# Kernel tuning notes

Hardware: AMD Instinct MI355X
Metric: run time of the kernel (lower is better)

The kernel has to match this reference:

```python
import math
import jax
import jax.numpy as jnp
from jax import lax

D_MODEL = 1024
BATCH = 8
SEQ = 2048
DEPTH = 2

N_BRANCH = 4
MIX_W = D_MODEL // 2
RMS_EPS = 1e-6
HG_DK = 128
HG_HEADS = MIX_W // HG_DK
HG_DV = MIX_W // HG_HEADS
HG_CHUNK = 64
HG_TINY = 1e-30
RW_HEAD = 64
RW_HEADS = MIX_W // RW_HEAD
RW_DECAY_LORA = 64
RW_A_LORA = 64
RW_V_LORA = 32
RW_G_LORA = 128
RW_LN_EPS = 64e-5
S5_GROUP = 16
S5_GROUPS = MIX_W // S5_GROUP
S5_STATE = 64
MB_HEADDIM = 64
MB_HEADS = MIX_W // MB_HEADDIM
MB_GROUPS = 2
MB_STATE = 128
MB_CONV = 4
MB_CHUNK = 128
FF_HIDDEN = -(-8 * D_MODEL // (3 * 256)) * 256
GATE_COLS = N_BRANCH * D_MODEL
HG_COLS = 4 * MIX_W
RW_COLS = 3 * MIX_W + RW_DECAY_LORA + RW_A_LORA + RW_G_LORA
S5_COLS = MIX_W
MB_XBC = MIX_W + 2 * MB_GROUPS * MB_STATE
MB_COLS = MIX_W + MB_XBC + MB_HEADS
IN_COLS = GATE_COLS + HG_COLS + RW_COLS + S5_COLS + MB_COLS


def rmsnorm(x, w):
    xf = x.astype(jnp.float32)
    y = xf * lax.rsqrt(jnp.mean(xf * xf, axis=-1, keepdims=True) + RMS_EPS)
    return (y * w.astype(jnp.float32)).astype(x.dtype)


def causal_shift(z):
    return jnp.pad(z, ((0, 0), (1, 0), (0, 0)))[:, :-1]


def segsum_exp(a):
    T = a.shape[-1]
    rep = jnp.broadcast_to(a[..., :, None], a.shape + (T,))
    strict = jnp.tril(jnp.ones((T, T), dtype=bool), -1)
    cs = jnp.cumsum(jnp.where(strict, rep, 0.0), axis=-2)
    return jnp.where(jnp.tril(jnp.ones((T, T), dtype=bool)), jnp.exp(cs), 0.0)


def hgrn2_mixer(z, lower_bound, norm_w):
    bsz, seq, _ = z.shape
    nc = seq // HG_CHUNK
    q, f, i, g = jnp.split(z.astype(jnp.float32), 4, axis=-1)
    lb = lower_bound.astype(jnp.float32)
    q = jax.nn.silu(q)
    log_f = jnp.log(jnp.maximum(lb + (1.0 - lb) * jax.nn.sigmoid(f), HG_TINY))
    k = (1.0 - lb) * jax.nn.sigmoid(-f)

    def to_chunks(t):
        return t.reshape(bsz, nc, HG_CHUNK, HG_HEADS, -1).transpose(1, 0, 3, 2, 4)

    causal = jnp.tril(jnp.ones((HG_CHUNK, HG_CHUNK), dtype=bool))[None, None, :, :, None]

    def chunk_step(state, inp):
        qc, kc, vc, lfc = inp
        b = jnp.cumsum(lfc, axis=2)
        diff = b[:, :, :, None, :] - b[:, :, None, :, :]
        decay = jnp.where(causal, jnp.exp(jnp.where(causal, diff, 0.0)), 0.0)
        att = jnp.sum(qc[:, :, :, None, :] * kc[:, :, None, :, :] * decay, axis=-1)
        o = jnp.einsum('bhts,bhsv->bhtv', att, vc) + jnp.einsum('bhtk,bhkv->bhtv', qc * jnp.exp(b), state)
        b_last = b[:, :, -1:, :]
        state = (jnp.exp(b_last[:, :, 0, :])[..., None] * state
                 + jnp.einsum('bhsk,bhsv->bhkv', kc * jnp.exp(b_last - b), vc))
        return state, o

    state0 = jnp.zeros((bsz, HG_HEADS, HG_DK, HG_DV), jnp.float32)
    _, o = lax.scan(chunk_step, state0, (to_chunks(q), to_chunks(k), to_chunks(i), to_chunks(log_f)))
    o = o.transpose(1, 0, 3, 2, 4).reshape(bsz, seq, HG_HEADS, HG_DV)
    o = rmsnorm(o, norm_w.reshape(HG_HEADS, HG_DV)).reshape(bsz, seq, MIX_W)
    return (o * jax.nn.silu(g)).astype(z.dtype)


def rwkv7_recurrence(r, w, k, v, a, b):
    bsz, _, h, n = r.shape

    def step(state, inp):
        r_t, w_t, k_t, v_t, a_t, b_t = inp
        sa = jnp.einsum('bhvk,bhk->bhv', state, a_t)
        state = (state * w_t[:, :, None, :] + sa[..., None] * b_t[:, :, None, :]
                 + v_t[..., None] * k_t[:, :, None, :])
        return state, jnp.einsum('bhvk,bhk->bhv', state, r_t)

    xs = (jnp.moveaxis(r, 1, 0), jnp.moveaxis(w, 1, 0), jnp.moveaxis(k, 1, 0),
          jnp.moveaxis(v, 1, 0), jnp.moveaxis(a, 1, 0), jnp.moveaxis(b, 1, 0))
    _, y = lax.scan(step, jnp.zeros((bsz, h, n, n), jnp.float32), xs)
    return jnp.moveaxis(y, 0, 1)


def rwkv7_mixer(z, v_first, vres, mu, w0, w2, a0, a2, g2, k_k, k_a, r_k, ln_w, ln_b):
    bsz, seq, _ = z.shape
    zf = z.astype(jnp.float32)
    zs = zf + (causal_shift(zf) - zf) * mu
    r, k, v, xw, xa, xg = jnp.split(
        zs, [MIX_W, 2 * MIX_W, 3 * MIX_W, 3 * MIX_W + RW_DECAY_LORA,
             3 * MIX_W + RW_DECAY_LORA + RW_A_LORA], axis=-1)
    w_log = -jax.nn.softplus(-(w0 + jnp.tanh(xw) @ w2)) - 0.5
    decay = jnp.exp(-jnp.exp(w_log))
    if vres is None:
        v_first = v
    else:
        v0, v1, v2 = vres
        v = v + (v_first - v) * jax.nn.sigmoid(v0 + (v @ v1) @ v2)
    a = jax.nn.sigmoid(a0 + xa @ a2)
    g = jax.nn.sigmoid(xg) @ g2

    def heads(t):
        return t.reshape(bsz, seq, RW_HEADS, RW_HEAD)

    kk = heads(k * k_k)
    kk = kk / jnp.maximum(jnp.sqrt(jnp.sum(kk * kk, axis=-1, keepdims=True)), 1e-12)
    k = heads(k * (1.0 + (a - 1.0) * k_a))
    r, vh, ah = heads(r), heads(v), heads(a)
    y = rwkv7_recurrence(r, heads(decay), k, vh, -kk, kk * ah)
    mean = jnp.mean(y, axis=-1, keepdims=True)
    var = jnp.mean(jnp.square(y - mean), axis=-1, keepdims=True)
    y = ((y - mean) * lax.rsqrt(var + RW_LN_EPS) * ln_w.reshape(RW_HEADS, RW_HEAD)
         + ln_b.reshape(RW_HEADS, RW_HEAD))
    y = y + jnp.sum(r * k * r_k, axis=-1, keepdims=True) * vh
    y = y.reshape(bsz, seq, MIX_W) * g
    return y.astype(z.dtype), v_first


def complex_affine_combine(e1, e2):
    a1r, a1i, b1r, b1i = e1
    a2r, a2i, b2r, b2i = e2
    return (a2r * a1r - a2i * a1i, a2r * a1i + a2i * a1r,
            a2r * b1r - a2i * b1i + b2r, a2r * b1i + a2i * b1r + b2i)


def s5_mixer(z, a_re, a_im, b_re, b_im, c_re, c_im, d_skip, log_dt, w_glu, b_glu):
    bsz, seq, _ = z.shape
    u = z.astype(jnp.float32)
    ug = u.reshape(bsz, seq, S5_GROUPS, S5_GROUP)
    dt = jnp.exp(log_dt)[:, None]
    mag = jnp.exp(dt * a_re)
    lam_re, lam_im = mag * jnp.cos(dt * a_im), mag * jnp.sin(dt * a_im)
    den = a_re * a_re + a_im * a_im
    coef_re = ((lam_re - 1.0) * a_re + lam_im * a_im) / den
    coef_im = (lam_im * a_re - (lam_re - 1.0) * a_im) / den
    bb_re = coef_re[..., None] * b_re - coef_im[..., None] * b_im
    bb_im = coef_re[..., None] * b_im + coef_im[..., None] * b_re
    bu_re = jnp.einsum('bsgc,gnc->bsgn', ug, bb_re)
    bu_im = jnp.einsum('bsgc,gnc->bsgn', ug, bb_im)
    elems = (jnp.broadcast_to(lam_re, bu_re.shape), jnp.broadcast_to(lam_im, bu_re.shape), bu_re, bu_im)
    _, _, h_re, h_im = lax.associative_scan(complex_affine_combine, elems, axis=1)
    y = jnp.einsum('bsgn,gcn->bsgc', h_re, c_re) - jnp.einsum('bsgn,gcn->bsgc', h_im, c_im)
    y = y.reshape(bsz, seq, MIX_W) + d_skip * u
    y = jax.nn.gelu(y)
    y = y * jax.nn.sigmoid(y @ w_glu + b_glu)
    return y.astype(z.dtype)


def ssd_chunked(x, a, b, c):
    bsz, seq, h, p = x.shape
    nc = seq // MB_CHUNK
    x = x.reshape(bsz, nc, MB_CHUNK, h, p)
    b = b.reshape(bsz, nc, MB_CHUNK, h, -1)
    c = c.reshape(bsz, nc, MB_CHUNK, h, -1)
    a = a.reshape(bsz, nc, MB_CHUNK, h).transpose(0, 3, 1, 2)
    a_cum = jnp.cumsum(a, axis=-1)
    scores = jnp.einsum('bclhn,bcshn->bhcls', c, b) * segsum_exp(a)
    y_diag = jnp.einsum('bhcls,bcshp->bclhp', scores, x)
    decay_states = jnp.exp(a_cum[..., -1:] - a_cum)
    states = jnp.einsum('bclhn,bhcl,bclhp->bchpn', b, decay_states, x)
    states = jnp.concatenate([jnp.zeros_like(states[:, :1]), states], axis=1)
    decay_chunk = segsum_exp(jnp.pad(a_cum[..., -1], ((0, 0), (0, 0), (1, 0))))
    states = jnp.einsum('bhzc,bchpn->bzhpn', decay_chunk, states)[:, :-1]
    y_off = jnp.einsum('bclhn,bchpn,bhcl->bclhp', c, states, jnp.exp(a_cum))
    return (y_diag + y_off).reshape(bsz, seq, h, p)


def mamba2_mixer(z, conv_w, conv_b, dt_bias, a_log, d_skip, norm_w):
    bsz, seq, _ = z.shape
    zf = z.astype(jnp.float32)
    gate, xbc, dt_raw = jnp.split(zf, [MIX_W, MIX_W + MB_XBC], axis=-1)
    xp = jnp.pad(xbc, ((0, 0), (MB_CONV - 1, 0), (0, 0)))
    conv = conv_b
    for j in range(MB_CONV):
        conv = conv + xp[:, j:j + seq] * conv_w[j]
    xbc = jax.nn.silu(conv)
    xs, bm, cm = jnp.split(xbc, [MIX_W, MIX_W + MB_GROUPS * MB_STATE], axis=-1)
    rep = MB_HEADS // MB_GROUPS
    bm = jnp.repeat(bm.reshape(bsz, seq, MB_GROUPS, MB_STATE), rep, axis=2)
    cm = jnp.repeat(cm.reshape(bsz, seq, MB_GROUPS, MB_STATE), rep, axis=2)
    xs = xs.reshape(bsz, seq, MB_HEADS, MB_HEADDIM)
    dt = jax.nn.softplus(dt_raw + dt_bias)
    a = -jnp.exp(a_log.astype(jnp.float32))
    y = ssd_chunked(xs * dt[..., None], a * dt, bm, cm) + d_skip[:, None] * xs
    y = rmsnorm(y.reshape(bsz, seq, MIX_W) * jax.nn.silu(gate), norm_w)
    return y.astype(z.dtype)


def swiglu(h, w_in, w_out):
    gate, up = jnp.split(h @ w_in, 2, axis=-1)
    return (jax.nn.silu(gate) * up) @ w_out


def setup_inputs(seed: int = 0) -> dict:
    key = jax.random.key(seed)
    keys = jax.random.split(key, 48)
    counter = [0]

    def nk():
        counter[0] += 1
        return keys[counter[0] - 1]

    def nrm(shape, scale):
        return scale * jax.random.normal(nk(), shape, jnp.float32)

    def unif(shape, lo, hi):
        return jax.random.uniform(nk(), shape, jnp.float32, lo, hi)

    L = DEPTH
    Lv = DEPTH - 1
# ... rest of the reference not shown
```

## Files before the change

kernel.hip:

```cpp
#include <hip/hip_runtime.h>
#include <hip/hip_cooperative_groups.h>
#include <cstdio>
#include <cstdint>
namespace cg = cooperative_groups;

#ifndef COOP
#define COOP 1
#endif

#define LAS __attribute__((address_space(3)))
typedef unsigned short bf16_t;
typedef __attribute__((ext_vector_type(8))) short bf16x8;
typedef __attribute__((ext_vector_type(4))) float f32x4;
typedef __attribute__((ext_vector_type(4))) unsigned u32x4;

constexpr int T_TOK = 16384, SEQ = 2048, DM = 1024;
constexpr int IN_COLS = 9992, NZ = 5896, ZS = 5904;
constexpr int ZHG = 0, ZRW = 2048, ZS5 = 3840, ZMB = 4352;
constexpr int FFH = 2816;
constexpr int NPH_LAYER = 10, NPHASES = 21;

constexpr size_t OFF_WTIN   = 0;
constexpr size_t OFF_WTGATE = OFF_WTIN + (size_t)5896 * 1024 * 2;
constexpr size_t OFF_WTBR   = OFF_WTGATE + (size_t)4096 * 1024 * 2;
// ... 60 lines not shown
__device__ __forceinline__ float quad_sum(float x) {
  x += __builtin_bit_cast(float, __builtin_amdgcn_update_dpp(0, __builtin_bit_cast(int, x), 0xB1, 0xF, 0xF, true));
  x += __builtin_bit_cast(float, __builtin_amdgcn_update_dpp(0, __builtin_bit_cast(int, x), 0x4E, 0xF, 0xF, true));
  return x;
}
__device__ __forceinline__ float oct_sum(float x) {
  x = quad_sum(x);
  x += __builtin_bit_cast(float, __builtin_amdgcn_update_dpp(0, __builtin_bit_cast(int, x), 0x141, 0xF, 0xF, true));
  return x;
}
__device__ __forceinline__ float sum16(float x) {
  x += __shfl_xor(x, 1); x += __shfl_xor(x, 2); x += __shfl_xor(x, 4); x += __shfl_xor(x, 8);
  return x;
}
__device__ __forceinline__ float sum64(float x) {
  x = sum16(x); x += __shfl_xor(x, 16); x += __shfl_xor(x, 32);
  return x;
}

__device__ __forceinline__ int opaque_tid() {
  int t = threadIdx.x;
  asm volatile("" : "+v"(t));
  return t;
}

template <int BN>
__device__ __forceinline__ void gemm_mainloop(f32x4 (&acc)[4][BN / 32], const bf16_t* A, int lda, int m0,
                                              const bf16_t* Bt, int ldb, int n0, int nmax, int K, char* smem, const int tid) {
  const int lane = tid & 63, wid = tid >> 6, wm = wid >> 1, wn = wid & 1;
  const int q = tid & 7, r0 = tid >> 3;
  unsigned offA[4], offB[BN / 32];
#pragma unroll
  for (int i = 0; i < 4; ++i) offA[i] = ((unsigned)(m0 + r0 + 32 * i) * (unsigned)lda + (unsigned)q * 8u) * 2u;
#pragma unroll
  for (int i = 0; i < BN / 32; ++i) {
    int row = n0 + r0 + 32 * i;
    row = row < nmax ? row : nmax;
    offB[i] = ((unsigned)row * (unsigned)ldb + (unsigned)q * 8u) * 2u;
  }
  const unsigned sto = (unsigned)r0 * 128u + (unsigned)((q ^ ((r0 >> 1) & 7)) << 4);
  unsigned aoff[4], boff[BN / 32];
#pragma unroll
  for (int mi = 0; mi < 4; ++mi) {
    int row = wm * 64 + mi * 16 + (lane & 15);
    aoff[mi] = (unsigned)row * 128u + (unsigned)(((lane >> 4) ^ ((row >> 1) & 7)) << 4);
  }
#pragma unroll
  for (int ni = 0; ni < BN / 32; ++ni) {
    int row = wn * (BN / 2) + ni * 16 + (lane & 15);
    boff[ni] = (unsigned)row * 128u + (unsigned)(((lane >> 4) ^ ((row >> 1) & 7)) << 4);
  }
  const char* Ab = reinterpret_cast<const char*>(A);
  const char* Bb = reinterpret_cast<const char*>(Bt);
  const int nk = K >> 6;
  constexpr bool WIDE = (BN == 128);
  u32x4 Ra0, Ra1, Ra2, Ra3, Rb0, Rb1, Rb2, Rb3;
  u32x4 Qa0, Qa1, Qa2, Qa3, Qb0, Qb1, Qb2, Qb3;
#define GLOAD(P, TILE)                                                         \
  {                                                                            \
    const char* Ak_ = Ab + (size_t)(TILE) * 128;                               \
    const char* Bk_ = Bb + (size_t)(TILE) * 128;                               \
    P##a0 = *reinterpret_cast<const u32x4*>(Ak_ + offA[0]);                    \
    P##a1 = *reinterpret_cast<const u32x4*>(Ak_ + offA[1]);                    \
    P##a2 = *reinterpret_cast<const u32x4*>(Ak_ + offA[2]);                    \
    P##a3 = *reinterpret_cast<const u32x4*>(Ak_ + offA[3]);                    \
    P##b0 = *reinterpret_cast<const u32x4*>(Bk_ + offB[0]);                    \
    P##b1 = *reinterpret_cast<const u32x4*>(Bk_ + offB[1]);                    \
    if (WIDE) {                                                                \
      P##b2 = *reinterpret_cast<const u32x4*>(Bk_ + offB[BN / 32 - 2]);        \
      P##b3 = *reinterpret_cast<const u32x4*>(Bk_ + offB[BN / 32 - 1]);        \
    }                                                                          \
  }
#define SSTORE(P, BUF)                                                         \
  {                                                                            \
    char* ad_ = smem + (BUF) * 16384 + sto;                                    \
    char* bd_ = smem + 32768 + (BUF) * (BN * 128) + sto;                       \
    *reinterpret_cast<u32x4*>(ad_) = P##a0;                                    \
    *reinterpret_cast<u32x4*>(ad_ + 4096) = P##a1;                             \
    *reinterpret_cast<u32x4*>(ad_ + 8192) = P##a2;                             \
    *reinterpret_cast<u32x4*>(ad_ + 12288) = P##a3;                            \
    *reinterpret_cast<u32x4*>(bd_) = P##b0;                                    \
    *reinterpret_cast<u32x4*>(bd_ + 4096) = P##b1;                             \
    if (WIDE) {                                                                \
      *reinterpret_cast<u32x4*>(bd_ + 8192) = P##b2;                           \
      *reinterpret_cast<u32x4*>(bd_ + 12288) = P##b3;                          \
    }                                                                          \
  }
#define COMPUTE(BUF)                                                           \
  {                                                                            \
    const char* a_s = smem + (BUF) * 16384;                                    \
    const char* b_s = smem + 32768 + (BUF) * (BN * 128);                       \
    _Pragma("unroll") for (int ks = 0; ks < 2; ++ks) {                         \
      bf16x8 af[4], bfr[BN / 32];                                              \
      _Pragma("unroll") for (int mi = 0; mi < 4; ++mi)                         \
          af[mi] = *reinterpret_cast<const bf16x8*>(a_s + (aoff[mi] ^ (ks * 64)));       \
      _Pragma("unroll") for (int ni = 0; ni < BN / 32; ++ni)                   \
          bfr[ni] = *reinterpret_cast<const bf16x8*>(b_s + (boff[ni] ^ (ks * 64)));      \
      _Pragma("unroll") for (int mi = 0; mi < 4; ++mi)                         \
        _Pragma("unroll") for (int ni = 0; ni < BN / 32; ++ni)                 \
          acc[mi][ni] = __builtin_amdgcn_mfma_f32_16x16x32_bf16(bfr[ni], af[mi], acc[mi][ni], 0, 0, 0); \
    }                                                                          \
  }
  if constexpr (WIDE && false) {
    GLOAD(R, 0);
    SSTORE(R, 0);
    GLOAD(R, 1);
    if (nk > 2) GLOAD(Q, 2);
    __syncthreads();
#pragma unroll 1
    for (int kt = 0; kt < nk; kt += 2) {
      __builtin_amdgcn_sched_barrier(0);
      COMPUTE(0);
      __builtin_amdgcn_sched_barrier(0);
      SSTORE(R, 1);
      if (kt + 3 < nk) GLOAD(R, kt + 3);
      __syncthreads();
      __builtin_amdgcn_sched_barrier(0);
      COMPUTE(1);
      __builtin_amdgcn_sched_barrier(0);
      if (kt + 2 < nk) SSTORE(Q, 0);
      if (kt + 4 < nk) GLOAD(Q, kt + 4);
      __syncthreads();
    }
  } else {
    GLOAD(R, 0);
    SSTORE(R, 0);
    __syncthreads();
#pragma unroll 1
    for (int kt = 0; kt < nk; ++kt) {
      const int buf = kt & 1;
      const bool more = (kt + 1 < nk);
      if (more) GLOAD(R, kt + 1);
      __builtin_amdgcn_sched_barrier(0);
      COMPUTE(buf);
      __builtin_amdgcn_sched_barrier(0);
      if (more) SSTORE(R, buf ^ 1);
      __syncthreads();
    }
  }
#undef GLOAD
#undef SSTORE
#undef COMPUTE
}

template <int BN>
__device__ __forceinline__ void zero_acc(f32x4 (&acc)[4][BN / 32]) {
#pragma unroll
  for (int mi = 0; mi < 4; ++mi)
#pragma unroll
    for (int ni = 0; ni < BN / 32; ++ni) acc[mi][ni] = f32x4{0.f, 0.f, 0.f, 0.f};
}

#define RAW_BARRIER() do { asm volatile("s_waitcnt lgkmcnt(0)" ::: "memory"); __builtin_amdgcn_s_barrier(); } while (0)
__device__ __forceinline__ void gemm_mainloop_big(f32x4 (&acc)[8][4], const bf16_t* A, int lda, int m0, const bf16_t* Bt,
                                                  int ldb, int n0, int nmax, int K, char* smem, const int tid) {
  const int lane = tid & 63, wid = tid >> 6, wm = wid >> 1, wn = wid & 1;
  unsigned gA[4], gB[2];
#pragma unroll
  for (int i = 0; i < 4; ++i) {
    const int row = (wid * 4 + i) * 16 + (lane >> 2);
    const int q = (lane & 3) ^ ((row >> 2) & 3);
    gA[i] = ((unsigned)(m0 + row) * (unsigned)lda + (unsigned)q * 8u) * 2u;
  }
#pragma unroll
  for (int i = 0; i < 2; ++i) {
    const int row = (wid * 2 + i) * 16 + (lane >> 2);
    const int q = (lane & 3) ^ ((row >> 2) & 3);
    int grow = n0 + row;
    grow = grow < nmax ? grow : nmax;
    gB[i] = ((unsigned)grow * (unsigned)ldb + (unsigned)q * 8u) * 2u;
  }
  unsigned aoff[8], boff[4];
#pragma unroll
  for (int mi = 0; mi < 8; ++mi) {
    int row = wm * 128 + mi * 16 + (lane & 15);
    aoff[mi] = (unsigned)row * 64u + (unsigned)(((lane >> 4) ^ ((row >> 2) & 3)) << 4);
  }
#pragma unroll
  for (int ni = 0; ni < 4; ++ni) {
    int row = wn * 64 + ni * 16 + (lane & 15);
    boff[ni] = 16384u + (unsigned)row * 64u + (unsigned)(((lane >> 4) ^ ((row >> 2) & 3)) << 4);
  }
  const char* Ab = reinterpret_cast<const char*>(A);
  const char* Bb = reinterpret_cast<const char*>(Bt);
  const int nk = K >> 5;
  char* ldsA = smem + wid * 4096;
  char* ldsB = smem + 16384 + wid * 2048;
#define BG_GLDS(TILE, ST)                                                                                           \
  {                                                                                                                 \
    const char* Ak_ = Ab + (size_t)(TILE) * 64;                                                                     \
    const char* Bk_ = Bb + (size_t)(TILE) * 64;                                                                     \
    char* la_ = ldsA + (ST) * 24576;                                                                                \
    char* lb_ = ldsB + (ST) * 24576;                                                                                \
    __builtin_amdgcn_global_load_lds((const unsigned*)(Ak_ + gA[0]), (LAS unsigned*)(la_), 16, 0, 0);              \
    __builtin_amdgcn_global_load_lds((const unsigned*)(Ak_ + gA[1]), (LAS unsigned*)(la_ + 1024), 16, 0, 0);       \
    __builtin_amdgcn_global_load_lds((const unsigned*)(Ak_ + gA[2]), (LAS unsigned*)(la_ + 2048), 16, 0, 0);       \
    __builtin_amdgcn_global_load_lds((const unsigned*)(Ak_ + gA[3]), (LAS unsigned*)(la_ + 3072), 16, 0, 0);       \
    __builtin_amdgcn_global_load_lds((const unsigned*)(Bk_ + gB[0]), (LAS unsigned*)(lb_), 16, 0, 0);              \
    __builtin_amdgcn_global_load_lds((const unsigned*)(Bk_ + gB[1]), (LAS unsigned*)(lb_ + 1024), 16, 0, 0);       \
  }
#define BG_COMPUTE(ST)                                                                                              \
  {                                                                                                                 \
    const char* s_ = smem + (ST) * 24576;                                                                           \
    bf16x8 bfr[4], af[8];                                                                                           \
    _Pragma("unroll") for (int ni = 0; ni < 4; ++ni) bfr[ni] = *reinterpret_cast<const bf16x8*>(s_ + boff[ni]);     \
    _Pragma("unroll") for (int mi = 0; mi < 8; ++mi) af[mi] = *reinterpret_cast<const bf16x8*>(s_ + aoff[mi]);      \
    __builtin_amdgcn_sched_barrier(0);                                                                              \
    _Pragma("unroll") for (int mi = 0; mi < 8; ++mi)                                                                \
      _Pragma("unroll") for (int ni = 0; ni < 4; ++ni)                                                              \
        acc[mi][ni] = __builtin_amdgcn_mfma_f32_16x16x32_bf16(bfr[ni], af[mi], acc[mi][ni], 0, 0, 0);               \
  }
  asm volatile("s_waitcnt vmcnt(0)" ::: "memory");
  BG_GLDS(0, 0);
  BG_GLDS(1, 1);
  int st = 0;
#pragma unroll 1
  for (int kt = 0; kt < nk - 1; ++kt) {
    asm volatile("s_waitcnt vmcnt(6)" ::: "memory");
    RAW_BARRIER();
    if (kt + 2 < nk) {
      const int st2 = (st >= 1) ? st - 1 : 2;
      BG_GLDS(kt + 2, st2);
    }
    __builtin_amdgcn_sched_barrier(0);
    BG_COMPUTE(st);
    __builtin_amdgcn_sched_barrier(0);
    st = (st == 2) ? 0 : st + 1;
  }
  asm volatile("s_waitcnt vmcnt(0)" ::: "memory");
  RAW_BARRIER();
  BG_COMPUTE(st);
  RAW_BARRIER();
#undef BG_GLDS
#undef BG_COMPUTE
}

__device__ __forceinline__ void zero_acc_big(f32x4 (&acc)[8][4]) {
#pragma unroll
  for (int mi = 0; mi < 8; ++mi)
#pragma unroll
    for (int ni = 0; ni < 4; ++ni) acc[mi][ni] = f32x4{0.f, 0.f, 0.f, 0.f};
}

__device__ __forceinline__ void conv_tile(const float* src, int ld, int nlimit, int k0, int n0, bf16_t* dst, int Kd, int mode,
                                          char* smem, const int tid) {
  float* sT = reinterpret_cast<float*>(smem);
#pragma unroll
  for (int i = 0; i < 16; ++i) {
    int kk = i * 4 + (tid >> 6), nn = tid & 63;
    float v = (n0 + nn < nlimit) ? src[(size_t)(k0 + kk) * ld + n0 + nn] : 0.f;
    sT[kk * 65 + nn] = v;
  }
  __syncthreads();
  {
    int nn = tid >> 2, kq = tid & 3;
    int n = n0 + nn;
    if (n < nlimit) {
      int drow = n;
      if (mode == 1) {
        if (n < FFH) drow = (n >> 4) * 32 + (n & 15);
        else { int j = n - FFH; drow = (j >> 4) * 32 + 16 + (j & 15); }
      }
      unsigned pk[8];
#pragma unroll
      for (int j = 0; j < 8; ++j) pk[j] = pack2(sT[(kq * 16 + 2 * j) * 65 + nn], sT[(kq * 16 + 2 * j + 1) * 65 + nn]);
      uint4* d = reinterpret_cast<uint4*>(dst + (size_t)drow * Kd + k0 + kq * 16);
      d[0] = uint4{pk[0], pk[1], pk[2], pk[3]};
      d[1] = uint4{pk[4], pk[5], pk[6], pk[7]};
    }
  }
  __syncthreads();
}

__device__ __forceinline__ void rmsnorm_row_to_bf16(const float* x, const float* w, bf16_t* out, const int lane) {
  float4 v[4];
  float ss = 0.f;
#pragma unroll
  for (int i = 0; i < 4; ++i) {
    v[i] = *reinterpret_cast<const float4*>(x + i * 256 + lane * 4);
    ss += v[i].x * v[i].x + v[i].y * v[i].y + v[i].z * v[i].z + v[i].w * v[i].w;
  }
  ss = sum64(ss);
  float rstd = rsqrtf(ss * (1.f / 1024.f) + 1e-6f);
#pragma unroll
  for (int i = 0; i < 4; ++i) {
    float4 ww = *reinterpret_cast<const float4*>(w + i * 256 + lane * 4);
    uint2 o;
    o.x = pack2(v[i].x * rstd * ww.x, v[i].y * rstd * ww.y);
    o.y = pack2(v[i].z * rstd * ww.z, v[i].w * rstd * ww.w);
    *reinterpret_cast<uint2*>(out + i * 256 + lane * 4) = o;
  }
}

constexpr int CT_IN = 157 * 16, CT_BR = 512, CT_OUT = 256, CT_F1 = 88 * 16, CT_F2 = 44 * 16, CT_GLU = 64;
constexpr int CT_TOTAL = CT_IN + CT_BR + CT_OUT + CT_F1 + CT_F2 + CT_GLU;

__device__ __forceinline__ void convert_one(const Params& p, int l, int c, char* smem, const int tid) {
  char* ws = p.ws;
  if (c < CT_IN) {
    int nt = c >> 4, kt = c & 15;
    const float* src = p.in[I_W_IN] + (size_t)l * 1024 * IN_COLS;
    if (nt < 64) conv_tile(src, IN_COLS, IN_COLS, kt * 64, nt * 64, (bf16_t*)(ws + WOFF_GATE(l)), 1024, 0, smem, tid);
    else conv_tile(src + 4096, IN_COLS, IN_COLS - 4096, kt * 64, (nt - 64) * 64, (bf16_t*)(ws + OFF_WTIN), 1024, 0, smem, tid);
    return;
  }
  c -= CT_IN;
  if (c < CT_BR) {
    int kb = c >> 7, r = c & 127, nt = r >> 3, kt = r & 7;
    const float* src = p.in[I_W_BRANCH] + ((size_t)l * 4 + kb) * 512 * 1024;
    conv_tile(src, 1024, 1024, kt * 64, nt * 64, (bf16_t*)(ws + WOFF(OFF_WTBR, l)) + (size_t)kb * 1024 * 512, 512, 0, smem, tid);
    return;
  }
  c -= CT_BR;
  if (c < CT_OUT) {
    int nt = c >> 4, kt = c & 15;
    conv_tile(p.in[I_W_OUT] + (size_t)l * 1024 * 1024, 1024, 1024, kt * 64, nt * 64, (bf16_t*)(ws + WOFF(OFF_WTOUT, l)), 1024, 0, smem, tid);
    return;
  }
  c -= CT_OUT;
  if (c < CT_F1) {
    int nt = c >> 4, kt = c & 15;
    conv_tile(p.in[I_W_FFN_IN] + (size_t)l * 1024 * 5632, 5632, 5632, kt * 64, nt * 64, (bf16_t*)(ws + WOFF(OFF_WTF1, l)), 1024, 1, smem, tid);
    return;
  }
  c -= CT_F1;
  if (c < CT_F2) {
    int nt = c / 44, kt = c % 44;
    conv_tile(p.in[I_W_FFN_OUT] + (size_t)l * FFH * 1024, 1024, 1024, kt * 64, nt * 64, (bf16_t*)(ws + WOFF(OFF_WTF2, l)), FFH, 0, smem, tid);
    return;
  }
  c -= CT_F2;
  {
    int nt = c >> 3, kt = c & 7;
    conv_tile(p.in[I_S5_WGLU] + (size_t)l * 512 * 512, 512, 512, kt * 64, nt * 64, (bf16_t*)(ws + WOFF(OFF_WTGLU, l)), 512, 0, smem, tid);
  }
}

constexpr int CT_LORA = 41;
__device__ __forceinline__ void convert_lora(const Params& p, int l, int c, char* smem, const int tid) {
  char* lo = p.ws + OFF_LORA + (size_t)l * LORA_STRIDE;
  if (c < 16) { int nt = c >> 1, kt = c & 1;
    conv_tile(p.in[I_RW_G2] + (size_t)l * 128 * 512, 512, 512, kt * 64, nt * 64, (bf16_t*)(lo + LO_G2), 128, 0, smem, tid); return; }
  c -= 16;
  if (c < 8) { conv_tile(p.in[I_RW_W2] + (size_t)l * 64 * 512, 512, 512, 0, c * 64, (bf16_t*)(lo + LO_W2), 64, 0, smem, tid); return; }
  c -= 8;
  if (c < 8) { conv_tile(p.in[I_RW_A2] + (size_t)l * 64 * 512, 512, 512, 0, c * 64, (bf16_t*)(lo + LO_A2), 64, 0, smem, tid); return; }
  c -= 8;
  if (l == 0) return;
  if (c < 8) { conv_tile(p.in[I_RW_V1] + (size_t)(l - 1) * 512 * 32, 32, 32, c * 64, 0, (bf16_t*)(lo + LO_V1), 512, 0, smem, tid); return; }
  {
    const float* src = p.in[I_RW_V2] + (size_t)(l - 1) * 32 * 512;
    bf16_t* dst = (bf16_t*)(lo + LO_V2);
    for (int e = tid; e < 32 * 512; e += 256) { int ch = e >> 5, r = e & 31; dst[e] = f2bf(src[r * 512 + ch]); }
  }
}

template <int J>
__device__ __forceinline__ void lora_mfma(const char* sIn, int rowb, const bf16_t* Wt, f32x4 (&acc)[8], const int tid) {
  const int lane = tid & 63, w = tid >> 6;
#pragma unroll
  for (int i = 0; i < 8; ++i) acc[i] = f32x4{0.f, 0.f, 0.f, 0.f};
#pragma unroll
  for (int ks = 0; ks < J / 32; ++ks) {
    const bf16x8 a = *reinterpret_cast<const bf16x8*>(sIn + (lane & 15) * rowb + (ks * 32 + 8 * (lane >> 4)) * 2);
#pragma unroll
    for (int i = 0; i < 8; ++i) {
      const bf16x8 b = *reinterpret_cast<const bf16x8*>(Wt + (size_t)((w * 8 + i) * 16 + (lane & 15)) * J + ks * 32 + 8 * (lane >> 4));
      acc[i] = __builtin_amdgcn_mfma_f32_16x16x32_bf16(a, b, acc[i], 0, 0, 0);
    }
  }
}

__device__ void phase_convert_norm(const Params& p, int l, char* smem) {
  const int tid = opaque_tid();
  const int nconv = (l == 0) ? CT_TOTAL + 2 * CT_LORA : 0;
  const int ntask = nconv + T_TOK / 4;
  const float* xsrc = (l == 0) ? p.in[I_X] : p.out;
  for (int t = blockIdx.x; t < ntask; t += gridDim.x) {
    if (t < nconv) {
      if (t < CT_TOTAL) convert_one(p, l, t, smem, tid);
      else { int c = t - CT_TOTAL; convert_lora(p, c / CT_LORA, c % CT_LORA, smem, tid); __syncthreads(); }
    } else {
      int row = (t - nconv) * 4 + (tid >> 6);
      rmsnorm_row_to_bf16(xsrc + (size_t)row * DM, p.in[I_NORM_MIX] + l * DM, (bf16_t*)(p.ws + OFF_U) + (size_t)row * DM, tid & 63);
    }
  }
}
// ... 617 lines not shown
      if (kq == 0) *reinterpret_cast<float2*>(sY + t * 64 + vrow) = float2{y0, y1};
    }
    __builtin_amdgcn_sched_barrier(0);
    __syncthreads();
    {
      float4 y4 = *reinterpret_cast<const float4*>(sY + st * 64 + c4);
      float4 v4 = *reinterpret_cast<const float4*>(sV + st * 64 + c4);
      float bon = sBonus[st];
      float mean = sum16(y4.x + y4.y + y4.z + y4.w) * (1.f / 64.f);
      float dx = y4.x - mean, dy = y4.y - mean, dz = y4.z - mean, dw = y4.w - mean;
      float var = sum16(dx * dx + dy * dy + dz * dz + dw * dw) * (1.f / 64.f);
      float rs = rsqrtf(var + 64e-5f);
      float o0 = dx * rs * lnw[0] + lnb[0] + bon * v4.x;
      float o1 = dy * rs * lnw[1] + lnb[1] + bon * v4.y;
      float o2 = dz * rs * lnw[2] + lnb[2] + bon * v4.z;
      float o3 = dw * rs * lnw[3] + lnb[3] + bon * v4.w;
      uint2 o;
      o.x = pack2(o0, o1); o.y = pack2(o2, o3);
      *reinterpret_cast<uint2*>(Z + (size_t)(t0 + st) * ZS + ZRW + 1024 + ch) = o;
    }
    RW_PROCESS();
    __syncthreads();
  }
#undef RW_LOAD
#undef RW_PROCESS
}

__device__ void phase_scans(const Params& p, int l, char* smem, int scan_mask = 15) {
  for (int t = blockIdx.x; t < 256; t += gridDim.x) {
    int type = t & 3, idx = t >> 2;
    if (!((scan_mask >> type) & 1)) continue;
#ifndef SCM
#define SCM 15
#endif
    if (type == 0) { if (SCM & 1) rw_scan(p, l, idx, smem); }
    else if (type == 1) { if (SCM & 2) hg_scan(p, l, idx, smem); }
    else if (type == 2) { if (SCM & 4) mb_scan(p, l, idx, smem); }
    else { if (SCM & 8) s5_scan(p, l, idx, smem); }
    __syncthreads();
  }
  if (l + 1 < 2) {
    const int tid = opaque_tid();
    const int nb = (gridDim.x > 256) ? (int)gridDim.x - 256 : (int)gridDim.x;
    const int b0 = (gridDim.x > 256) ? (int)blockIdx.x - 256 : (int)blockIdx.x;
    if (b0 >= 0)
      for (int c = b0; c < CT_TOTAL; c += nb) convert_one(p, l + 1, c, smem, tid);
  }
}

__device__ __forceinline__ void unpack8(const uint4& v, float (&f)[8]) {
  f[0] = bf2f((bf16_t)(v.x & 0xffff)); f[1] = bf2f((bf16_t)(v.x >> 16));
  f[2] = bf2f((bf16_t)(v.y & 0xffff)); f[3] = bf2f((bf16_t)(v.y >> 16));
  f[4] = bf2f((bf16_t)(v.z & 0xffff)); f[5] = bf2f((bf16_t)(v.z >> 16));
  f[6] = bf2f((bf16_t)(v.w & 0xffff)); f[7] = bf2f((bf16_t)(v.w >> 16));
}

__device__ void phase_post(const Params& p, int l, char* smem) {
  bf16_t* Z = (bf16_t*)(p.ws + OFF_Z);
  const int tid = opaque_tid(), lane = tid & 63, wid = tid >> 6;
  constexpr int N_ROWT = T_TOK / 4, N_RWT = T_TOK / 16, N_GLU = 128 * 4, N_NORM = T_TOK / 4;
  const float* xsrc = (l == 0) ? p.in[I_X] : p.out;
  for (int t = blockIdx.x; t < N_ROWT + N_RWT + N_GLU + N_NORM; t += gridDim.x) {
    if (t < N_ROWT) {
      const int row = t * 4 + wid;
      {
        bf16_t* op = Z + (size_t)row * ZS + ZHG + 1024 + lane * 8;
        uint4 ov = *reinterpret_cast<const uint4*>(op);
        uint4 gv = *reinterpret_cast<const uint4*>(op + 512);
        float o[8], g[8];
        unpack8(ov, o); unpack8(gv, g);
        float ss = 0.f;
#pragma unroll
        for (int e = 0; e < 8; ++e) ss += o[e] * o[e];
        ss = sum16(ss);
        float rstd = rsqrtf(ss * (1.f / 128.f) + 1e-6f);
        const float* nw = p.in[I_HG_NW] + l * 512 + lane * 8;
        float r[8];
#pragma unroll
        for (int e = 0; e < 8; ++e) r[e] = o[e] * rstd * nw[e] * siluf_(g[e]);
        *reinterpret_cast<uint4*>(op) = uint4{pack2(r[0], r[1]), pack2(r[2], r[3]), pack2(r[4], r[5]), pack2(r[6], r[7])};
      }
      {
        bf16_t* op = Z + (size_t)row * ZS + ZMB + lane * 8;
        uint4 ov = *reinterpret_cast<const uint4*>(op);
        float o[8];
        unpack8(ov, o);
        float ss = 0.f;
#pragma unroll
        for (int e = 0; e < 8; ++e) ss += o[e] * o[e];
        ss = sum64(ss);
        float rstd = rsqrtf(ss * (1.f / 512.f) + 1e-6f);
        const float* nw = p.in[I_MB_NW] + l * 512 + lane * 8;
        float r[8];
#pragma unroll
        for (int e = 0; e < 8; ++e) r[e] = o[e] * rstd * nw[e];
        *reinterpret_cast<uint4*>(op) = uint4{pack2(r[0], r[1]), pack2(r[2], r[3]), pack2(r[4], r[5]), pack2(r[6], r[7])};
      }
    } else if (t < N_ROWT + N_RWT) {
      const int row0 = (t - N_ROWT) * 16;
      char* sXg = smem;
      const float* mu = p.in[I_RW_MU] + l * 1792 + 1664;
      for (int e = tid; e < 2048; e += 256) {
        int tok = e >> 7, j = e & 127;
        int row = row0 + tok, sq = row & (SEQ - 1);
        *reinterpret_cast<bf16_t*>(sXg + tok * 272 + j * 2) = f2bf(fsigmoid(rw_shift(Z, row, sq, 1664 + j, mu[j])));
      }
      __syncthreads();
      f32x4 acc[8];
      lora_mfma<128>(sXg, 272, (const bf16_t*)(p.ws + OFF_LORA + (size_t)l * LORA_STRIDE + LO_G2), acc, tid);
#pragma unroll
      for (int i = 0; i < 8; ++i)
#pragma unroll
        for (int jj = 0; jj < 4; ++jj) {
          bf16_t* yp = Z + (size_t)(row0 + (lane >> 4) * 4 + jj) * ZS + ZRW + 1024 + (wid * 8 + i) * 16 + (lane & 15);
          *yp = f2bf(bf2f(*yp) * acc[i][jj]);
        }
      __syncthreads();
    } else if (t < N_ROWT + N_RWT + N_GLU) {
      const int tt = t - N_ROWT - N_RWT, mt = tt >> 2, nt = tt & 3;
      const int wm = wid >> 1, wn = wid & 1;
      f32x4 acc[4][4];
      zero_acc<128>(acc);
      gemm_mainloop<128>(acc, Z + ZS5, ZS, mt * 128, (const bf16_t*)(p.ws + WOFF(OFF_WTGLU, l)), 512, nt * 128, 511, 512, smem, tid);
      const float* bg = p.in[I_S5_BGLU] + l * 512;
#pragma unroll
      for (int mi = 0; mi < 4; ++mi)
#pragma unroll
        for (int ni = 0; ni < 4; ++ni) {
          int col = nt * 128 + wn * 64 + ni * 16 + (lane >> 4) * 4;
          int row = mt * 128 + wm * 64 + mi * 16 + (lane & 15);
          float4 b4 = *reinterpret_cast<const float4*>(bg + col);
          uint2 yv = *reinterpret_cast<const uint2*>(Z + (size_t)row * ZS + ZS5 + col);
          float y0 = bf2f((bf16_t)(yv.x & 0xffff)), y1 = bf2f((bf16_t)(yv.x >> 16));
          float y2 = bf2f((bf16_t)(yv.y & 0xffff)), y3 = bf2f((bf16_t)(yv.y >> 16));
          uint2 o;
          o.x = pack2(y0 * sigmoidf_(acc[mi][ni][0] + b4.x), y1 * sigmoidf_(acc[mi][ni][1] + b4.y));
          o.y = pack2(y2 * sigmoidf_(acc[mi][ni][2] + b4.z), y3 * sigmoidf_(acc[mi][ni][3] + b4.w));
          *reinterpret_cast<uint2*>(Z + (size_t)row * ZS + ZMB + 1024 + col) = o;
        }
    } else {
      const int row = (t - N_ROWT - N_RWT - N_GLU) * 4 + wid;
      rmsnorm_row_to_bf16(xsrc + (size_t)row * DM, p.in[I_NORM_MIX] + l * DM, (bf16_t*)(p.ws + OFF_U) + (size_t)row * DM, tid & 63);
    }
  }
}

__device__ void phase_merge(const Params& p, int l, char* smem) {
  bf16_t* Z = (bf16_t*)(p.ws + OFF_Z);
  const bf16_t* U = (const bf16_t*)(p.ws + OFF_U);
  const bf16_t* Wg = (const bf16_t*)(p.ws + WOFF_GATE(l));
  const bf16_t* Wb = (const bf16_t*)(p.ws + WOFF(OFF_WTBR, l));
  const int tid = opaque_tid();
  const int lane = tid & 63, wid = tid >> 6, wm = wid >> 1, wn = wid & 1;
  for (int t = blockIdx.x; t < tile_count(128, 16); t += gridDim.x) {
    int mt, nt;
    if (!tile_map(t, 16, mt, nt)) continue;
    f32x4 accm[4][2];
    zero_acc<64>(accm);
    for (int kb = 0; kb < 4; ++kb) {
      f32x4 g[4][2], pr[4][2];
      zero_acc<64>(g);
      zero_acc<64>(pr);
      gemm_mainloop<64>(g, U, 1024, mt * 128, Wg + (size_t)kb * 1024 * 1024, 1024, nt * 64, 1023, 1024, smem, tid);
      const int ycol = (kb == 0) ? (ZHG + 1024) : (kb == 1) ? (ZRW + 1024) : (kb == 2) ? (ZMB + 1024) : ZMB;
      gemm_mainloop<64>(pr, Z + ycol, ZS, mt * 128, Wb + (size_t)kb * 1024 * 512, 512, nt * 64, 1023, 512, smem, tid);
#pragma unroll
      for (int mi = 0; mi < 4; ++mi)
#pragma unroll
        for (int ni = 0; ni < 2; ++ni)
#pragma unroll
          for (int j = 0; j < 4; ++j) accm[mi][ni][j] = fmaf(sigmoidf_(g[mi][ni][j]), pr[mi][ni][j], accm[mi][ni][j]);
    }
#pragma unroll
    for (int mi = 0; mi < 4; ++mi)
#pragma unroll
      for (int ni = 0; ni < 2; ++ni) {
        int col = nt * 64 + wn * 32 + ni * 16 + (lane >> 4) * 4;
        int row = mt * 128 + wm * 64 + mi * 16 + (lane & 15);
        uint2 o;
        o.x = pack2(accm[mi][ni][0], accm[mi][ni][1]);
        o.y = pack2(accm[mi][ni][2], accm[mi][ni][3]);
        *reinterpret_cast<uint2*>(Z + (size_t)row * ZS + col) = o;
      }
  }
}

__device__ void phase_resid_gemm(const Params& p, const bf16_t* A, int lda, const bf16_t* Wt, int K, const float* xold, char* smem) {
  const int tid = opaque_tid();
  const int lane = tid & 63, wid = tid >> 6, wm = wid >> 1, wn = wid & 1;
  for (int t = blockIdx.x; t < tile_count(64, 8); t += gridDim.x) {
    int mt, nt;
    if (!tile_map(t, 8, mt, nt)) continue;
    f32x4 acc[8][4];
    zero_acc_big(acc);
    gemm_mainloop_big(acc, A, lda, mt * 256, Wt, K, nt * 128, 1023, K, smem, tid);
#pragma unroll
    for (int mi = 0; mi < 8; ++mi)
#pragma unroll
      for (int ni = 0; ni < 4; ++ni) {
        int col = nt * 128 + wn * 64 + ni * 16 + (lane >> 4) * 4;
        int row = mt * 256 + wm * 128 + mi * 16 + (lane & 15);
        size_t o = (size_t)row * DM + col;
        float4 xo = *reinterpret_cast<const float4*>(xold + o);
        float4 r = float4{xo.x + acc[mi][ni][0], xo.y + acc[mi][ni][1], xo.z + acc[mi][ni][2], xo.w + acc[mi][ni][3]};
        *reinterpret_cast<float4*>(p.out + o) = r;
      }
  }
}

__device__ void phase_ffn_in(const Params& p, int l, char* smem) {
  const bf16_t* U = (const bf16_t*)(p.ws + OFF_U);
  const bf16_t* Wt = (const bf16_t*)(p.ws + WOFF(OFF_WTF1, l));
  bf16_t* H = (bf16_t*)(p.ws + OFF_Z);
  const int tid = opaque_tid();
  const int lane = tid & 63, wid = tid >> 6, wm = wid >> 1, wn = wid & 1;
  for (int t = blockIdx.x; t < tile_count(64, 44); t += gridDim.x) {
    int mt, nt;
    if (!tile_map(t, 44, mt, nt)) continue;
    f32x4 acc[8][4];
    zero_acc_big(acc);
    gemm_mainloop_big(acc, U, 1024, mt * 256, Wt, 1024, nt * 128, 5631, 1024, smem, tid);
#pragma unroll
    for (int mi = 0; mi < 8; ++mi)
#pragma unroll
      for (int q = 0; q < 2; ++q) {
        int hcol = ((nt * 128 + wn * 64 + q * 32) >> 1) + (lane >> 4) * 4;
        int row = mt * 256 + wm * 128 + mi * 16 + (lane & 15);
        uint2 o;
        o.x = pack2(fsilu(acc[mi][2 * q][0]) * acc[mi][2 * q + 1][0], fsilu(acc[mi][2 * q][1]) * acc[mi][2 * q + 1][1]);
        o.y = pack2(fsilu(acc[mi][2 * q][2]) * acc[mi][2 * q + 1][2], fsilu(acc[mi][2 * q][3]) * acc[mi][2 * q + 1][3]);
        *reinterpret_cast<uint2*>(H + (size_t)row * FFH + hcol) = o;
      }
  }
}

__device__ void phase_final(const Params& p) {
  const int tid = opaque_tid();
  const int lane = tid & 63;
  const float* w = p.in[I_NORM_FINAL];
  for (int t = blockIdx.x; t < T_TOK / 4; t += gridDim.x) {
    int row = t * 4 + (tid >> 6);
    float* x = p.out + (size_t)row * DM;
    float4 v[4];
    float ss = 0.f;
#pragma unroll
    for (int i = 0; i < 4; ++i) {
      v[i] = *reinterpret_cast<const float4*>(x + i * 256 + lane * 4);
      ss += v[i].x * v[i].x + v[i].y * v[i].y + v[i].z * v[i].z + v[i].w * v[i].w;
    }
    ss = sum64(ss);
    float rstd = rsqrtf(ss * (1.f / 1024.f) + 1e-6f);
#pragma unroll
    for (int i = 0; i < 4; ++i) {
      float4 ww = *reinterpret_cast<const float4*>(w + i * 256 + lane * 4);
      float4 o = float4{v[i].x * rstd * ww.x, v[i].y * rstd * ww.y, v[i].z * rstd * ww.z, v[i].w * rstd * ww.w};
      *reinterpret_cast<float4*>(x + i * 256 + lane * 4) = o;
    }
  }
}

template <int SUB>
__device__ __forceinline__ void run_phase(const Params& p, int l, char* smem) {
  if (SUB == 0) phase_convert_norm(p, l, smem);
  else if (SUB == 1) phase_inproj(p, smem);
  else if (SUB == 2) phase_rwprep(p, l, smem);
  else if (SUB == 3) phase_scans(p, l, smem);
  else if (SUB == 4) phase_post(p, l, smem);
  else if (SUB == 5) phase_merge(p, l, smem);
  else if (SUB == 6) phase_resid_gemm(p, (const bf16_t*)(p.ws + OFF_Z), ZS, (const bf16_t*)(p.ws + WOFF(OFF_WTOUT, l)), 1024,
                                      (l == 0) ? p.in[I_X] : p.out, smem);
  else if (SUB == 7) phase_norm_only(p, p.out, p.in[I_NORM_FFN] + l * DM);
  else if (SUB == 8) phase_ffn_in(p, l, smem);
  else if (SUB == 9) phase_resid_gemm(p, (const bf16_t*)(p.ws + OFF_Z), FFH, (const bf16_t*)(p.ws + WOFF(OFF_WTF2, l)), FFH, p.out, smem);
  else phase_final(p);
}

#ifndef PHM
#define PHM 0xFFFF
#endif
#define XB_TMO      128
#define XB_XCNT(j)  (256  + 64 * (j))
#define XB_XSUB(j)  (1280 + 64 * (j))
#define XB_XGEN(j)  (2304 + 64 * (j))
#define XB_TOP      3328
#define XB_TOPGEN   3392
#define XCD_BAR_WORDS 3456
#define XB_SPIN_CAP (1u << 18)
#define LAS __attribute__((address_space(3)))

__device__ __forceinline__ unsigned xb_ld(unsigned* p)              { return __hip_atomic_load(p, __ATOMIC_RELAXED, __HIP_MEMORY_SCOPE_AGENT); }
__device__ __forceinline__ unsigned xb_add(unsigned* p, unsigned v) { return __hip_atomic_fetch_add(p, v, __ATOMIC_RELAXED, __HIP_MEMORY_SCOPE_AGENT); }
__device__ __forceinline__ unsigned xb_xcc_id() { return (unsigned)__builtin_amdgcn_s_getreg((3 << 11) | 20) & 0xFu; }
#define XB_SPIN(cond, bar) do { unsigned _sp = 0; while (cond) { __builtin_amdgcn_s_sleep(1); \
    if ((++_sp & 255u) == 0u) { if (xb_ld(&(bar)[XB_TMO])) break; if (_sp > XB_SPIN_CAP) { atomicAdd(&(bar)[XB_TMO], 1u); break; } } } } while (0)

struct XcdBarrier {
    unsigned* bar; unsigned x;
    volatile LAS unsigned* st;
};

__device__ __forceinline__ XcdBarrier xcd_barrier_post(unsigned* bar, volatile LAS unsigned* st) {
    XcdBarrier b; b.bar = bar; b.x = xb_xcc_id(); b.st = st;
    if (threadIdx.x == 0) (void)xb_add(&bar[XB_XCNT(b.x)], 1u);
    return b;
}
__device__ __forceinline__ void xcd_barrier_complete(unsigned* bar, unsigned x, unsigned& nloc, unsigned& nx) {
    const unsigned G = gridDim.x * gridDim.y * gridDim.z;
    unsigned sum, cnt, mine, sp = 0u;
    for (;;) {
        sum = 0u; cnt = 0u; mine = 0u;
#pragma unroll
        for (unsigned j = 0; j < 16; ++j) { const unsigned c = xb_ld(&bar[XB_XCNT(j)]); sum += c; cnt += (c > 0u) ? 1u : 0u; mine = (j == x) ? c : mine; }
        if (sum == G) break;
        __builtin_amdgcn_s_sleep(1);
        if ((++sp & 255u) == 0u) { if (xb_ld(&bar[XB_TMO])) break; if (sp > XB_SPIN_CAP) { atomicAdd(&bar[XB_TMO], 1u); break; } }
    }
    nloc = mine > 0u ? mine : 1u; nx = cnt > 0u ? cnt : 1u;
}

__device__ __forceinline__ void xcd_barrier(const XcdBarrier& b) {
    asm volatile("s_waitcnt vmcnt(0)" ::: "memory");
    __syncthreads();
    if (threadIdx.x == 0) {
        unsigned* bar = b.bar;
        __builtin_amdgcn_s_waitcnt(0);
        unsigned nloc = b.st[0], nx = b.st[1];
        if (nloc == 0u) { xcd_barrier_complete(bar, b.x, nloc, nx); b.st[0] = nloc; b.st[1] = nx; }
        const unsigned old = xb_add(&bar[XB_XSUB(b.x)], 1u);
        const unsigned gen = old / nloc;
        if (old + 1u == (gen + 1u) * nloc) {
// ... 117 lines not shown
```

Before: 4.724 ms.

## Widen merge-phase tiles to 128x128 and route through global_load_lds mainloop

Generalizes the big global_load_lds GEMM mainloop into a template over the M tile height and uses it, with 128 rows, in the branch-merge phase. Merge tiles grow from 128x64 to 128x128, halving the tile count. The gate and projection GEMMs now run one after another through a single accumulator, with the sigmoid gates packed to bf16 in registers between them. This aims to cut reloads of the A operands and use the faster direct-to-LDS load path. In exchange it adds register pressure and rounds the gate values to bf16.

```diff
diff --git a/kernel.hip b/kernel.hip
--- a/kernel.hip
+++ b/kernel.hip
@@ -236,13 +236,18 @@
 }
 
 #define RAW_BARRIER() do { asm volatile("s_waitcnt lgkmcnt(0)" ::: "memory"); __builtin_amdgcn_s_barrier(); } while (0)
-__device__ __forceinline__ void gemm_mainloop_big(f32x4 (&acc)[8][4], const bf16_t* A, int lda, int m0, const bf16_t* Bt,
-                                                  int ldb, int n0, int nmax, int K, char* smem, const int tid) {
+template <int MROWS>
+__device__ __forceinline__ void gemm_mainloop_glds(f32x4 (&acc)[MROWS / 32][4], const bf16_t* A, int lda, int m0, const bf16_t* Bt,
+                                                   int ldb, int n0, int nmax, int K, char* smem, const int tid) {
+  constexpr int NA = MROWS / 64;
+  constexpr int NMI = MROWS / 32;
+  constexpr int STAGE = (MROWS + 128) * 64;
+  constexpr int BOFF = MROWS * 64;
   const int lane = tid & 63, wid = tid >> 6, wm = wid >> 1, wn = wid & 1;
-  unsigned gA[4], gB[2];
-#pragma unroll
-  for (int i = 0; i < 4; ++i) {
-    const int row = (wid * 4 + i) * 16 + (lane >> 2);
+  unsigned gA[NA], gB[2];
+#pragma unroll
+  for (int i = 0; i < NA; ++i) {
+    const int row = (wid * NA + i) * 16 + (lane >> 2);
     const int q = (lane & 3) ^ ((row >> 2) & 3);
     gA[i] = ((unsigned)(m0 + row) * (unsigned)lda + (unsigned)q * 8u) * 2u;
   }
@@ -254,43 +259,41 @@
     grow = grow < nmax ? grow : nmax;
     gB[i] = ((unsigned)grow * (unsigned)ldb + (unsigned)q * 8u) * 2u;
   }
-  unsigned aoff[8], boff[4];
-#pragma unroll
-  for (int mi = 0; mi < 8; ++mi) {
-    int row = wm * 128 + mi * 16 + (lane & 15);
+  unsigned aoff[NMI], boff[4];
+#pragma unroll
+  for (int mi = 0; mi < NMI; ++mi) {
+    int row = wm * (MROWS / 2) + mi * 16 + (lane & 15);
     aoff[mi] = (unsigned)row * 64u + (unsigned)(((lane >> 4) ^ ((row >> 2) & 3)) << 4);
   }
 #pragma unroll
   for (int ni = 0; ni < 4; ++ni) {
     int row = wn * 64 + ni * 16 + (lane & 15);
-    boff[ni] = 16384u + (unsigned)row * 64u + (unsigned)(((lane >> 4) ^ ((row >> 2) & 3)) << 4);
+    boff[ni] = (unsigned)BOFF + (unsigned)row * 64u + (unsigned)(((lane >> 4) ^ ((row >> 2) & 3)) << 4);
   }
   const char* Ab = reinterpret_cast<const char*>(A);
   const char* Bb = reinterpret_cast<const char*>(Bt);
   const int nk = K >> 5;
-  char* ldsA = smem + wid * 4096;
-  char* ldsB = smem + 16384 + wid * 2048;
+  char* ldsA = smem + wid * (NA * 1024);
+  char* ldsB = smem + BOFF + wid * 2048;
 #define BG_GLDS(TILE, ST)                                                                                           \
   {                                                                                                                 \
     const char* Ak_ = Ab + (size_t)(TILE) * 64;                                                                     \
     const char* Bk_ = Bb + (size_t)(TILE) * 64;                                                                     \
-    char* la_ = ldsA + (ST) * 24576;                                                                                \
-    char* lb_ = ldsB + (ST) * 24576;                                                                                \
-    __builtin_amdgcn_global_load_lds((const unsigned*)(Ak_ + gA[0]), (LAS unsigned*)(la_), 16, 0, 0);              \
-    __builtin_amdgcn_global_load_lds((const unsigned*)(Ak_ + gA[1]), (LAS unsigned*)(la_ + 1024), 16, 0, 0);       \
-    __builtin_amdgcn_global_load_lds((const unsigned*)(Ak_ + gA[2]), (LAS unsigned*)(la_ + 2048), 16, 0, 0);       \
-    __builtin_amdgcn_global_load_lds((const unsigned*)(Ak_ + gA[3]), (LAS unsigned*)(la_ + 3072), 16, 0, 0);       \
+    char* la_ = ldsA + (ST) * STAGE;                                                                                \
+    char* lb_ = ldsB + (ST) * STAGE;                                                                                \
+    _Pragma("unroll") for (int i_ = 0; i_ < NA; ++i_)                                                               \
+      __builtin_amdgcn_global_load_lds((const unsigned*)(Ak_ + gA[i_]), (LAS unsigned*)(la_ + i_ * 1024), 16, 0, 0); \
     __builtin_amdgcn_global_load_lds((const unsigned*)(Bk_ + gB[0]), (LAS unsigned*)(lb_), 16, 0, 0);              \
     __builtin_amdgcn_global_load_lds((const unsigned*)(Bk_ + gB[1]), (LAS unsigned*)(lb_ + 1024), 16, 0, 0);       \
   }
 #define BG_COMPUTE(ST)                                                                                              \
   {                                                                                                                 \
-    const char* s_ = smem + (ST) * 24576;                                                                           \
-    bf16x8 bfr[4], af[8];                                                                                           \
+    const char* s_ = smem + (ST) * STAGE;                                                                           \
+    bf16x8 bfr[4], af[NMI];                                                                                         \
     _Pragma("unroll") for (int ni = 0; ni < 4; ++ni) bfr[ni] = *reinterpret_cast<const bf16x8*>(s_ + boff[ni]);     \
-    _Pragma("unroll") for (int mi = 0; mi < 8; ++mi) af[mi] = *reinterpret_cast<const bf16x8*>(s_ + aoff[mi]);      \
+    _Pragma("unroll") for (int mi = 0; mi < NMI; ++mi) af[mi] = *reinterpret_cast<const bf16x8*>(s_ + aoff[mi]);    \
     __builtin_amdgcn_sched_barrier(0);                                                                              \
-    _Pragma("unroll") for (int mi = 0; mi < 8; ++mi)                                                                \
+    _Pragma("unroll") for (int mi = 0; mi < NMI; ++mi)                                                              \
       _Pragma("unroll") for (int ni = 0; ni < 4; ++ni)                                                              \
         acc[mi][ni] = __builtin_amdgcn_mfma_f32_16x16x32_bf16(bfr[ni], af[mi], acc[mi][ni], 0, 0, 0);               \
   }
@@ -300,7 +303,8 @@
   int st = 0;
 #pragma unroll 1
   for (int kt = 0; kt < nk - 1; ++kt) {
-    asm volatile("s_waitcnt vmcnt(6)" ::: "memory");
+    if constexpr (NA == 4) asm volatile("s_waitcnt vmcnt(6)" ::: "memory");
+    else asm volatile("s_waitcnt vmcnt(4)" ::: "memory");
     RAW_BARRIER();
     if (kt + 2 < nk) {
       const int st2 = (st >= 1) ? st - 1 : 2;
@@ -317,6 +321,10 @@
   RAW_BARRIER();
 #undef BG_GLDS
 #undef BG_COMPUTE
+}
+__device__ __forceinline__ void gemm_mainloop_big(f32x4 (&acc)[8][4], const bf16_t* A, int lda, int m0, const bf16_t* Bt,
+                                                  int ldb, int n0, int nmax, int K, char* smem, const int tid) {
+  gemm_mainloop_glds<256>(acc, A, lda, m0, Bt, ldb, n0, nmax, K, smem, tid);
 }
 
 __device__ __forceinline__ void zero_acc_big(f32x4 (&acc)[8][4]) {
@@ -1240,30 +1248,54 @@
   const bf16_t* Wb = (const bf16_t*)(p.ws + WOFF(OFF_WTBR, l));
   const int tid = opaque_tid();
   const int lane = tid & 63, wid = tid >> 6, wm = wid >> 1, wn = wid & 1;
-  for (int t = blockIdx.x; t < tile_count(128, 16); t += gridDim.x) {
+  for (int t = blockIdx.x; t < tile_count(128, 8); t += gridDim.x) {
     int mt, nt;
-    if (!tile_map(t, 16, mt, nt)) continue;
-    f32x4 accm[4][2];
-    zero_acc<64>(accm);
-    for (int kb = 0; kb < 4; ++kb) {
-      f32x4 g[4][2], pr[4][2];
-      zero_acc<64>(g);
-      zero_acc<64>(pr);
-      gemm_mainloop<64>(g, U, 1024, mt * 128, Wg + (size_t)kb * 1024 * 1024, 1024, nt * 64, 1023, 1024, smem, tid);
+    if (!tile_map(t, 8, mt, nt)) continue;
+    f32x4 accm[4][4];
+    zero_acc<128>(accm);
+    f32x4 a1[4][4];
+    zero_acc<128>(a1);
+    uint2 sg[4][4];
+#pragma unroll
+    for (int mi = 0; mi < 4; ++mi)
+#pragma unroll
+      for (int ni = 0; ni < 4; ++ni) sg[mi][ni] = uint2{0u, 0u};
+#pragma unroll 1
+    for (int sub = 0; sub < 8; ++sub) {
+      const int kb = sub >> 1, which = sub & 1;
       const int ycol = (kb == 0) ? (ZHG + 1024) : (kb == 1) ? (ZRW + 1024) : (kb == 2) ? (ZMB + 1024) : ZMB;
-      gemm_mainloop<64>(pr, Z + ycol, ZS, mt * 128, Wb + (size_t)kb * 1024 * 512, 512, nt * 64, 1023, 512, smem, tid);
-#pragma unroll
-      for (int mi = 0; mi < 4; ++mi)
-#pragma unroll
-        for (int ni = 0; ni < 2; ++ni)
-#pragma unroll
-          for (int j = 0; j < 4; ++j) accm[mi][ni][j] = fmaf(sigmoidf_(g[mi][ni][j]), pr[mi][ni][j], accm[mi][ni][j]);
+      const bf16_t* Ap = which ? (const bf16_t*)(Z + ycol) : U;
+      const int ldap = which ? ZS : 1024;
+      const bf16_t* Bp = which ? (Wb + (size_t)kb * 1024 * 512) : (Wg + (size_t)kb * 1024 * 1024);
+      const int Kp = which ? 512 : 1024;
+      gemm_mainloop_glds<128>(a1, Ap, ldap, mt * 128, Bp, Kp, nt * 128, 1023, Kp, smem, tid);
+      if (which == 0) {
+#pragma unroll
+        for (int mi = 0; mi < 4; ++mi)
+#pragma unroll
+          for (int ni = 0; ni < 4; ++ni) {
+            sg[mi][ni].x = pack2(fsigmoid(a1[mi][ni][0]), fsigmoid(a1[mi][ni][1]));
+            sg[mi][ni].y = pack2(fsigmoid(a1[mi][ni][2]), fsigmoid(a1[mi][ni][3]));
+            a1[mi][ni] = f32x4{0.f, 0.f, 0.f, 0.f};
+          }
+      } else {
+#pragma unroll
+        for (int mi = 0; mi < 4; ++mi)
+#pragma unroll
+          for (int ni = 0; ni < 4; ++ni) {
+            accm[mi][ni][0] = fmaf(bf2f((bf16_t)(sg[mi][ni].x & 0xffff)), a1[mi][ni][0], accm[mi][ni][0]);
+            accm[mi][ni][1] = fmaf(bf2f((bf16_t)(sg[mi][ni].x >> 16)), a1[mi][ni][1], accm[mi][ni][1]);
+            accm[mi][ni][2] = fmaf(bf2f((bf16_t)(sg[mi][ni].y & 0xffff)), a1[mi][ni][2], accm[mi][ni][2]);
+            accm[mi][ni][3] = fmaf(bf2f((bf16_t)(sg[mi][ni].y >> 16)), a1[mi][ni][3], accm[mi][ni][3]);
+            a1[mi][ni] = f32x4{0.f, 0.f, 0.f, 0.f};
+          }
+      }
     }
 #pragma unroll
     for (int mi = 0; mi < 4; ++mi)
 #pragma unroll
-      for (int ni = 0; ni < 2; ++ni) {
-        int col = nt * 64 + wn * 32 + ni * 16 + (lane >> 4) * 4;
+      for (int ni = 0; ni < 4; ++ni) {
+        int col = nt * 128 + wn * 64 + ni * 16 + (lane >> 4) * 4;
         int row = mt * 128 + wm * 64 + mi * 16 + (lane & 15);
         uint2 o;
         o.x = pack2(accm[mi][ni][0], accm[mi][ni][1]);
```

New measurement: 4.601 ms. -2.6%, faster.
